# Performance work log

Measured on AMD Instinct MI355X. Metric: run time of the kernel, lower is better.

## Reference

```python
"""One layer of a hybrid decoder trunk with two parallel token mixers and 16 prepended meta tokens.

Forgetting attention (FoX) and a causal Conformer convolution module read the same
RMS-normalised input. Each branch is projected back to D_MODEL, the two branches are
merged by per-channel sigmoid gates computed from that input, and one output projection
follows. A squared-ReLU MLP and a final RMSNorm come after. The meta tokens are dropped
from the output.

Inputs:  x (BATCH, SEQ, D_MODEL) float32, plus per-layer parameters stacked over DEPTH.
Output:  (BATCH, SEQ, D_MODEL).
"""
import jax, jax.numpy as jnp
from jax import lax
import numpy as np

D_MODEL = 1024
BATCH = 16
SEQ = 2048
DEPTH = 1

N_META = 16
N_HEADS = 16
HEAD_DIM = 64
D_ATTN = N_HEADS * HEAD_DIM
D_CONV = D_MODEL
CONV_WIDTH = 31
D_FF = 4 * D_MODEL
Q_BLOCK = 128
RMS_EPS = 1e-6
LN_EPS = 1e-5

PART_SIZES = [D_ATTN, D_ATTN, D_ATTN, N_HEADS, 2 * D_CONV, D_MODEL, D_MODEL]
PART_OFFSETS = [int(o) for o in np.cumsum([0] + PART_SIZES)]
N_IN = PART_OFFSETS[-1]


def rms_norm(x, g):
    xf = x.astype(jnp.float32)
    y = xf * lax.rsqrt(jnp.mean(xf * xf, axis=-1, keepdims=True) + RMS_EPS)
    return (y * g.astype(jnp.float32)).astype(x.dtype)


def layer_norm(x, g, b):
    xf = x.astype(jnp.float32)
    mu = jnp.mean(xf, axis=-1, keepdims=True)
    xc = xf - mu
    var = jnp.mean(xc * xc, axis=-1, keepdims=True)
    y = xc * lax.rsqrt(var + LN_EPS) * g.astype(jnp.float32) + b.astype(jnp.float32)
    return y.astype(x.dtype)


def forgetting_attention(q, k, v, fg_logit):
    """FoX attention. q,k,v: (B,T,H,Dh); fg_logit: (B,T,H).
    logit[t,s] = q_t.k_s/sqrt(Dh) + sum_{s<j<=t} log f_j, with s <= t.
    Query blocks: the meta tokens form their own leading block [0, N_META), then
    Q_BLOCK-sized blocks of real positions; block [q0,q1) reads keys [0,q1)."""
    T = q.shape[1]
    scale = HEAD_DIM ** -0.5
    log_f = jax.nn.log_sigmoid(fg_logit.astype(jnp.float32))
    cum = jnp.transpose(jnp.cumsum(log_f, axis=1), (0, 2, 1))
    starts = [0] + list(range(N_META, T, Q_BLOCK))
    ends = starts[1:] + [T]
    outs = []
    for q0, q1 in zip(starts, ends):
        s = jnp.einsum('bqhd,bkhd->bhqk', q[:, q0:q1], k[:, :q1]).astype(jnp.float32) * scale
        s = s + cum[:, :, q0:q1, None] - cum[:, :, None, :q1]
        causal = jnp.arange(q0, q1)[:, None] >= jnp.arange(q1)[None, :]
        s = jnp.where(causal, s, -jnp.inf)
        p = jax.nn.softmax(s, axis=-1).astype(v.dtype)
        outs.append(jnp.einsum('bhqk,bkhd->bqhd', p, v[:, :q1]))
    return jnp.concatenate(outs, axis=1)


def causal_depthwise_conv(u, w, b):
    """u: (B,T,C); w: (CONV_WIDTH, C); y[t] = sum_j w[j] * u[t-(W-1)+j] + b."""
    C = u.shape[-1]
    y = lax.conv_general_dilated(
        u, w[:, None, :].astype(u.dtype), window_strides=(1,),
        padding=((CONV_WIDTH - 1, 0),), dimension_numbers=('NWC', 'WIO', 'NWC'),
        feature_group_count=C)
    return y + b.astype(u.dtype)


def setup_inputs(seed: int = 0) -> dict:
    key = jax.random.key(seed)
    ks = jax.random.split(key, 20)
    nrm = lambda k, shape, fan_in: jax.random.normal(k, shape, jnp.float32) * (fan_in ** -0.5)
    gain = lambda k, shape: 1.0 + 0.02 * jax.random.normal(k, shape, jnp.float32)
    small = lambda k, shape: 0.02 * jax.random.normal(k, shape, jnp.float32)
    return {
        "x": jax.random.normal(ks[0], (BATCH, SEQ, D_MODEL), jnp.float32),
        "meta_tokens": jax.random.normal(ks[1], (N_META, D_MODEL), jnp.float32),
        "norm_mix_gain": gain(ks[2], (DEPTH, D_MODEL)),
        "w_in": nrm(ks[3], (DEPTH, D_MODEL, N_IN), D_MODEL),
        "b_forget": jax.random.uniform(ks[4], (DEPTH, N_HEADS), jnp.float32, 1.0, 6.0),
        "w_attn_out": nrm(ks[5], (DEPTH, D_ATTN, D_MODEL), D_ATTN),
        "b_glu": small(ks[6], (DEPTH, 2 * D_CONV)),
        "conv_dw_w": nrm(ks[7], (DEPTH, CONV_WIDTH, D_CONV), CONV_WIDTH),
        "conv_dw_b": small(ks[8], (DEPTH, D_CONV)),
        "conv_ln_gain": gain(ks[9], (DEPTH, D_CONV)),
        "conv_ln_bias": small(ks[10], (DEPTH, D_CONV)),
        "w_conv_out": nrm(ks[11], (DEPTH, D_CONV, D_MODEL), D_CONV),
        "b_conv_out": small(ks[12], (DEPTH, D_MODEL)),
        "w_out": nrm(ks[13], (DEPTH, D_MODEL, D_MODEL), D_MODEL),
        "norm_mlp_gain": gain(ks[14], (DEPTH, D_MODEL)),
        "w_mlp_up": nrm(ks[15], (DEPTH, D_MODEL, D_FF), D_MODEL),
        "w_mlp_down": nrm(ks[16], (DEPTH, D_FF, D_MODEL), D_FF),
        "final_norm_gain": gain(ks[17], (D_MODEL,)),
    }


def reference(x, meta_tokens, norm_mix_gain, w_in, b_forget, w_attn_out, b_glu,
              conv_dw_w, conv_dw_b, conv_ln_gain, conv_ln_bias, w_conv_out, b_conv_out,
              w_out, norm_mlp_gain, w_mlp_up, w_mlp_down, final_norm_gain):
    B = x.shape[0]
    meta = jnp.broadcast_to(meta_tokens[None].astype(x.dtype), (B, N_META, D_MODEL))
    h_res = jnp.concatenate([meta, x], axis=1)
    T = h_res.shape[1]
    o = PART_OFFSETS
    for l in range(DEPTH):
        hn = rms_norm(h_res, norm_mix_gain[l])
        w_l = w_in[l]
        part = lambda i: hn @ w_l[:, o[i]:o[i + 1]]
        q = part(0).reshape(B, T, N_HEADS, HEAD_DIM)
        k = part(1).reshape(B, T, N_HEADS, HEAD_DIM)
        v = part(2).reshape(B, T, N_HEADS, HEAD_DIM)
        fg = part(3) + b_forget[l]
        glu_in = part(4) + b_glu[l]
        gate_attn = jax.nn.sigmoid(part(5))
        gate_conv = jax.nn.sigmoid(part(6))

        a = forgetting_attention(q, k, v, fg).reshape(B, T, D_ATTN) @ w_attn_out[l]

        u = glu_in[..., :D_CONV] * jax.nn.sigmoid(glu_in[..., D_CONV:])
        c = causal_depthwise_conv(u, conv_dw_w[l], conv_dw_b[l])
        c = jax.nn.silu(layer_norm(c, conv_ln_gain[l], conv_ln_bias[l]))
        c = c @ w_conv_out[l] + b_conv_out[l]

        h_res = h_res + (gate_attn * a + gate_conv * c) @ w_out[l]

        hn = rms_norm(h_res, norm_mlp_gain[l])
        h_res = h_res + jnp.square(jax.nn.relu(hn @ w_mlp_up[l])) @ w_mlp_down[l]
    y = rms_norm(h_res, final_norm_gain)
    return y[:, N_META:]
```

## Files before the change

### kernel.hip

```cpp
#include <hip/hip_runtime.h>
#include <hip/hip_cooperative_groups.h>
#include <cstdio>
#include <cstdint>
namespace cg = cooperative_groups;
namespace pg8 {
#define PG8_LAS __attribute__((address_space(3)))
typedef unsigned short bf16_t;
typedef short bf16x8 __attribute__((ext_vector_type(8)));
typedef float f32x4 __attribute__((ext_vector_type(4)));
typedef unsigned u32x4 __attribute__((ext_vector_type(4)));
constexpr int BM = 256, BK = 64, HALF = 128, HTB = HALF * BK * 2  , STAGE_BYTES = 8 * HTB, NXCD = 8, WGM = 8;

__host__ __device__ __forceinline__ int lds_byte(int r, int c) { const int st = (r >> 4) * 2 + (c >> 5), rr = r & 15, cc = c & 31, ob = rr * 64 + cc * 2; return st * 1024 + (ob ^ (((ob >> 9) & 1) << 5)); }
__host__ __device__ __forceinline__ void stage_rc(int b, int& R, int& C) { const int st = b / 1024, sb = b % 1024, swz = sb ^ (((sb >> 9) & 1) << 5); R = (st >> 1) * 16 + swz / 64; C = (st & 1) * 32 + (swz % 64) / 2; }
__host__ __device__ __forceinline__ int perm32(int rho) { const int n = rho >> 4, i = rho & 15; return 8 * (i >> 2) + 4 * n + (i & 3); }

struct Unit { int pm, pn; };
struct Gemm { const bf16_t* A; const bf16_t* Bt; int M, N, K; };

struct StaticOrder {
    int nM, nN, nwg, G, c;
    __host__ __device__ void init(int M, int N, int G_, int c_) { nM = M / BM; nN = N / BM; nwg = nM * nN; G = G_; c = c_; }
    __host__ __device__ bool next(int i, Unit& u) const {
        const long L = (long)i * G + c; if (L >= nwg) return false;
        int wgid = (int)L; { const int q = nwg / NXCD, r = nwg % NXCD, xcd = wgid % NXCD, off = wgid / NXCD; wgid = (xcd < r ? xcd * (q + 1) : r * (q + 1) + (xcd - r) * q) + off; }
        const int nig = WGM * nN, gid = wgid / nig, fm = gid * WGM, gsz = (nM - fm) < WGM ? (nM - fm) : WGM;
        u.pm = fm + ((wgid % nig) % gsz); u.pn = (wgid % nig) / gsz; return true;
    }
    __device__ __forceinline__ void a_ready(const Unit&) const {}
    __device__ __forceinline__ void done(const Unit&) const {}
};

__device__ __forceinline__ unsigned cvt_pk_bf16(float lo, float hi) { unsigned r; asm volatile("v_cvt_pk_bf16_f32 %0, %1, %2" : "=v"(r) : "v"(lo), "v"(hi)); return r; }
typedef unsigned u32x2 __attribute__((ext_vector_type(2)));
__device__ __forceinline__ float sigmoid_f(float x) { return __builtin_amdgcn_rcpf(1.0f + __builtin_amdgcn_exp2f(-1.4426950408889634f * x)); }

struct GemmPlain { const bf16_t* A; const bf16_t* Bt; int K;
    __device__ __forceinline__ const char* a_ptr(const Unit& u) const { return (const char*)A + (size_t)u.pm * (size_t)(BM * 2) * K; }
    __device__ __forceinline__ const char* b_ptr(const Unit& u) const { return (const char*)Bt + (size_t)u.pn * (size_t)(BM * 2) * K; } };
struct GemmBranch { const bf16_t* A0; const bf16_t* A1; const bf16_t* B0; const bf16_t* B1; int K;
    __device__ __forceinline__ const char* a_ptr(const Unit& u) const { return (const char*)(u.pn < 4 ? A0 : A1) + (size_t)u.pm * (size_t)(BM * 2) * K; }
    __device__ __forceinline__ const char* b_ptr(const Unit& u) const { return (const char*)(u.pn < 4 ? B0 : B1) + (size_t)(u.pn & 3) * (size_t)(BM * 2) * K; } };

struct InProjOrder {
    StaticOrder so;
    __device__ void init(int M, int N, int G_, int c_) { so.init(M, N, G_, c_); }
    __device__ bool next(int i, Unit& u) const {
        const long L = (long)i * so.G + so.c;
        if (L < so.nwg) return so.next(i, u);
        const int e = (int)(L - so.nwg); if (e >= 16) return false;
        u.pm = so.nM; u.pn = 4 + e; return true;
    }
    __device__ __forceinline__ void a_ready(const Unit&) const {}
    __device__ __forceinline__ void done(const Unit&) const {}
};

struct EpiInProj {
    static constexpr bool PERM = true, AFTER_DRAIN = false;
    bf16_t *Q, *Kb, *Vb, *Ub, *GA, *GC; const float* bglu; float c2;
    __device__ __forceinline__ void operator()(const f32x4 (&acc)[2][2][4][2], const Unit& u, int wr, int wc, int fr, int fq) const {
        const int row0 = u.pm * BM + wr * 64 + fr; const int pn = u.pn;
        if (pn >= 12 && pn < 20) {
            const int ch0 = (pn - 12) * 128 + wc * 32 + 8 * fq;
            f32x4 ba[2], bb[2];
#pragma unroll
            for (int n = 0; n < 2; ++n) { ba[n] = *(const f32x4*)(bglu + ch0 + 4 * n); bb[n] = *(const f32x4*)(bglu + 1024 + ch0 + 4 * n); }
#pragma unroll
            for (int ai = 0; ai < 2; ++ai)
#pragma unroll
                for (int m = 0; m < 4; ++m) {
                    bf16_t* rowp = Ub + (size_t)(row0 + ai * HALF + m * 16) * 1024 + ch0;
                    float o[8];
#pragma unroll
                    for (int n = 0; n < 2; ++n)
#pragma unroll
                        for (int e = 0; e < 4; ++e) { const float a = acc[ai][0][m][n][e] + ba[n][e], b = acc[ai][1][m][n][e] + bb[n][e]; o[4 * n + e] = a * sigmoid_f(b); }
                    u32x4 w; w.x = cvt_pk_bf16(o[0], o[1]); w.y = cvt_pk_bf16(o[2], o[3]); w.z = cvt_pk_bf16(o[4], o[5]); w.w = cvt_pk_bf16(o[6], o[7]);
                    *(u32x4*)rowp = w;
                }
            return;
        }
        bf16_t* base; int colt; float sc = 1.f; bool sg = false;
        if (pn < 4) { base = Q; colt = pn * BM; sc = c2; }
        else if (pn < 8) { base = Kb; colt = (pn - 4) * BM; }
        else if (pn < 12) { base = Vb; colt = (pn - 8) * BM; }
        else if (pn < 24) { base = GA; colt = (pn - 20) * BM; sg = true; }
        else { base = GC; colt = (pn - 24) * BM; sg = true; }
        const int col0 = colt + wc * 32 + 8 * fq;
#pragma unroll
        for (int ai = 0; ai < 2; ++ai)
#pragma unroll
            for (int m = 0; m < 4; ++m) { bf16_t* rowp = base + (size_t)(row0 + ai * HALF + m * 16) * 1024 + col0;
#pragma unroll
                for (int bj = 0; bj < 2; ++bj) { f32x4 v0 = acc[ai][bj][m][0], v1 = acc[ai][bj][m][1];
                    if (sg) {
#pragma unroll
                        for (int e = 0; e < 4; ++e) { v0[e] = sigmoid_f(v0[e]); v1[e] = sigmoid_f(v1[e]); } }
                    else { v0 = v0 * sc; v1 = v1 * sc; }
                    u32x4 w; w.x = cvt_pk_bf16(v0[0], v0[1]); w.y = cvt_pk_bf16(v0[2], v0[3]); w.z = cvt_pk_bf16(v1[0], v1[1]); w.w = cvt_pk_bf16(v1[2], v1[3]);
                    *(u32x4*)(rowp + bj * HALF) = w; } }
    }
};

__device__ __forceinline__ float bf_lo(unsigned w) { return __uint_as_float(w << 16); }
__device__ __forceinline__ float bf_hi(unsigned w) { return __uint_as_float(w & 0xffff0000u); }

struct EpiBranch {
    static constexpr bool PERM = true, AFTER_DRAIN = false;
    bf16_t* MM; const bf16_t *GA, *GC; const float* bc;
    __device__ __forceinline__ void operator()(const f32x4 (&acc)[2][2][4][2], const Unit& u, int wr, int wc, int fr, int fq) const {
        const int row0 = u.pm * BM + wr * 64 + fr; const bool cv = u.pn >= 4;
        const bf16_t* G = cv ? GC : GA; const int gcol0 = (u.pn & 3) * BM + wc * 32 + 8 * fq; const int ocol0 = u.pn * BM + wc * 32 + 8 * fq;
        f32x4 bv[2][2];
#pragma unroll
        for (int bj = 0; bj < 2; ++bj)
#pragma unroll
            for (int n = 0; n < 2; ++n) bv[bj][n] = cv ? *(const f32x4*)(bc + gcol0 + bj * HALF + 4 * n) : (f32x4){0.f, 0.f, 0.f, 0.f};
#pragma unroll
        for (int ai = 0; ai < 2; ++ai)
#pragma unroll
            for (int m = 0; m < 4; ++m) { const size_t r = (size_t)(row0 + ai * HALF + m * 16);
#pragma unroll
                for (int bj = 0; bj < 2; ++bj) {
                    const u32x4 g = *(const u32x4*)(G + r * 1024 + gcol0 + bj * HALF);
                    const f32x4 v0 = acc[ai][bj][m][0] + bv[bj][0], v1 = acc[ai][bj][m][1] + bv[bj][1];
                    u32x4 w;
                    w.x = cvt_pk_bf16(v0[0] * bf_lo(g.x), v0[1] * bf_hi(g.x)); w.y = cvt_pk_bf16(v0[2] * bf_lo(g.y), v0[3] * bf_hi(g.y));
                    w.z = cvt_pk_bf16(v1[0] * bf_lo(g.z), v1[1] * bf_hi(g.z)); w.w = cvt_pk_bf16(v1[2] * bf_lo(g.w), v1[3] * bf_hi(g.w));
                    *(u32x4*)(MM + r * 2048 + ocol0 + bj * HALF) = w; } }
    }
};

template <bool WRITE_XN> struct EpiResid {
    static constexpr bool PERM = false, AFTER_DRAIN = false;
    const float* base; float* out; float* ss; bf16_t* XN; const float* gain;
    __device__ __forceinline__ void operator()(const f32x4 (&acc)[2][2][4][2], const Unit& u, int wr, int wc, int fr, int fq) const {
        const int col0 = u.pn * BM + wc * 32 + 4 * fq;
        f32x4 gv[2][2];
        if (WRITE_XN) {
#pragma unroll
            for (int bj = 0; bj < 2; ++bj)
#pragma unroll
                for (int n = 0; n < 2; ++n) gv[bj][n] = *(const f32x4*)(gain + col0 + bj * HALF + n * 16);
        }
#pragma unroll
        for (int ai = 0; ai < 2; ++ai)
#pragma unroll
            for (int m = 0; m < 4; ++m) { const int r = u.pm * BM + ai * HALF + wr * 64 + m * 16 + fr; const size_t off = (size_t)r * 1024 + col0; float sq = 0.f;
#pragma unroll
                for (int bj = 0; bj < 2; ++bj)
#pragma unroll
                    for (int n = 0; n < 2; ++n) { const size_t o = off + bj * HALF + n * 16; const f32x4 h = *(const f32x4*)(base + o) + acc[ai][bj][m][n];
                        *(f32x4*)(out + o) = h; sq += (h[0] * h[0] + h[1] * h[1]) + (h[2] * h[2] + h[3] * h[3]);
                        if (WRITE_XN) { const f32x4 y = h * gv[bj][n]; u32x2 w; w.x = cvt_pk_bf16(y[0], y[1]); w.y = cvt_pk_bf16(y[2], y[3]); *(u32x2*)(XN + o) = w; } }
                sq += __shfl_xor(sq, 16); sq += __shfl_xor(sq, 32);
                if (fq == 0) atomicAdd(ss + r, sq); }
    }
};

struct EpiUp {
    static constexpr bool PERM = true, AFTER_DRAIN = false;
    bf16_t* H; const float* ss; float eps;
    __device__ __forceinline__ void operator()(const f32x4 (&acc)[2][2][4][2], const Unit& u, int wr, int wc, int fr, int fq) const {
        const int row0 = u.pm * BM + wr * 64 + fr; const int col0 = u.pn * BM + wc * 32 + 8 * fq;
#pragma unroll
        for (int ai = 0; ai < 2; ++ai)
#pragma unroll
            for (int m = 0; m < 4; ++m) { const int r = row0 + ai * HALF + m * 16; const float r2 = 1.0f / (ss[r] * (1.0f / 1024.0f) + eps);
                bf16_t* rowp = H + (size_t)r * 4096 + col0;
#pragma unroll
                for (int bj = 0; bj < 2; ++bj) { f32x4 v0 = acc[ai][bj][m][0], v1 = acc[ai][bj][m][1];
#pragma unroll
                    for (int e = 0; e < 4; ++e) { const float a = fmaxf(v0[e], 0.f), b = fmaxf(v1[e], 0.f); v0[e] = a * a * r2; v1[e] = b * b * r2; }
                    u32x4 w; w.x = cvt_pk_bf16(v0[0], v0[1]); w.y = cvt_pk_bf16(v0[2], v0[3]); w.z = cvt_pk_bf16(v1[0], v1[1]); w.w = cvt_pk_bf16(v1[2], v1[3]);
                    *(u32x4*)(rowp + bj * HALF) = w; } }
    }
};

template <class Epi, class Sched, class GG, bool ALIGN_EPI = false, bool SP2 = false>
__device__ __forceinline__ void gemm_phase(PG8_LAS unsigned char* lds, const GG g, const Sched& S, const Epi& E) {
    int tid_ = threadIdx.x; asm volatile("" : "+v"(tid_));
    const int tid = tid_, wid = __builtin_amdgcn_readfirstlane(tid >> 6), lane = tid & 63, wr = wid >> 2, wc = wid & 3, fr = lane & 15, fq = lane >> 4;
    const int K = g.K, nt = K / BK;
    unsigned voffA[2], voffB[2];
#pragma unroll
    for (int i = 0; i < 2; ++i) { int R, C; stage_rc(tid * 16 + i * 8192, R, C); const int Rb = Epi::PERM ? ((R & ~31) + perm32(R & 31)) : R;
        voffA[i] = (unsigned)(R * K + C) * 2u; voffB[i] = (unsigned)(Rb * K + C) * 2u; }
    const size_t kstep = (size_t)(BK * 2);
    const size_t hstep = (size_t)HALF * K * 2;
    const unsigned ldsw = (unsigned)wid * 1024u;
    const int aoff = lds_byte(wr * 64 + fr, fq * 8), boff = lds_byte(wc * 32 + fr, fq * 8);
#define PG8_SA(b, h) (((b) * 2 + (h)) * HTB)
#define PG8_SB(b, h) ((4 + (b) * 2 + (h)) * HTB)
#define PG8_STAGE(bufoff, gbase, voff) do { _Pragma("unroll") for (int _i = 0; _i < 2; ++_i) \
        __builtin_amdgcn_global_load_lds((const unsigned*)((const char*)(gbase) + (voff)[_i]), (PG8_LAS unsigned*)(lds + (bufoff) + ldsw + _i * 8192), 16, 0, 0); } while (0)
#define PG8_LDA(dst, b, h) do { _Pragma("unroll") for (int m = 0; m < 4; ++m) _Pragma("unroll") for (int k = 0; k < 2; ++k) dst[m][k] = *(const PG8_LAS bf16x8*)(lds + PG8_SA(b, h) + aoff + m * 2048 + k * 1024); } while (0)
#define PG8_LDB(dst, b, h) do { _Pragma("unroll") for (int n = 0; n < 2; ++n) _Pragma("unroll") for (int k = 0; k < 2; ++k) dst[n][k] = *(const PG8_LAS bf16x8*)(lds + PG8_SB(b, h) + boff + n * 2048 + k * 1024); } while (0)
#define PG8_MMA(ai, bj, At, Bt) do { __builtin_amdgcn_s_setprio(1); _Pragma("unroll") for (int m = 0; m < 4; ++m) _Pragma("unroll") for (int n = 0; n < 2; ++n) _Pragma("unroll") for (int k = 0; k < 2; ++k) \
        acc[ai][bj][m][n] = __builtin_amdgcn_mfma_f32_16x16x32_bf16(Bt[n][k], At[m][k], acc[ai][bj][m][n], 0, 0, 0); __builtin_amdgcn_s_setprio(0); } while (0)
#define PG8_WAIT_V(n) asm volatile("s_waitcnt vmcnt(" #n ")" ::: "memory")
#define PG8_WAIT_L(n) asm volatile("s_waitcnt lgkmcnt(" #n ")" ::: "memory")
#define PG8_BAR __builtin_amdgcn_s_barrier()
#define PG8_SCHED __builtin_amdgcn_sched_barrier(0)
    Unit cur, nxt; int ui = 0;
    if (!S.next(0, cur)) return;
    f32x4 acc[2][2][4][2];
#pragma unroll
    for (int a = 0; a < 2; ++a)
#pragma unroll
        for (int b = 0; b < 2; ++b)
#pragma unroll
            for (int m = 0; m < 4; ++m)
#pragma unroll
                for (int n = 0; n < 2; ++n) acc[a][b][m][n] = (f32x4){0.f, 0.f, 0.f, 0.f};
    bf16x8 At[4][2], B0[2][2], B1[2][2];
    const char* cA = g.a_ptr(cur); const char* cB = g.b_ptr(cur);
    S.a_ready(cur);
    if constexpr (SP2) {
        PG8_STAGE(PG8_SB(0, 0), cB, voffB); PG8_STAGE(PG8_SB(0, 1), cB + hstep, voffB); PG8_STAGE(PG8_SA(0, 0), cA, voffA); PG8_STAGE(PG8_SA(0, 1), cA + hstep, voffA);
        if (wr == 1) PG8_BAR;
        PG8_WAIT_V(2); PG8_BAR;
        PG8_STAGE(PG8_SB(1, 0), cB + kstep, voffB); PG8_STAGE(PG8_SA(1, 0), cA + kstep, voffA); PG8_STAGE(PG8_SB(1, 1), cB + hstep + kstep, voffB);
        PG8_WAIT_V(6); PG8_BAR;
    } else {
        PG8_STAGE(PG8_SB(0, 0), cB, voffB); PG8_STAGE(PG8_SA(0, 0), cA, voffA); PG8_STAGE(PG8_SB(0, 1), cB + hstep, voffB); PG8_STAGE(PG8_SA(0, 1), cA + hstep, voffA);
        if (wr == 1) PG8_BAR;
        PG8_WAIT_V(4); PG8_BAR;
        PG8_STAGE(PG8_SB(1, 0), cB + kstep, voffB); PG8_STAGE(PG8_SA(1, 0), cA + kstep, voffA); PG8_STAGE(PG8_SB(1, 1), cB + hstep + kstep, voffB);
        PG8_WAIT_V(6); PG8_BAR;
    }
    for (;;) {
        const bool has_next = S.next(ui + 1, nxt);
        const char* nA = has_next ? g.a_ptr(nxt) : cA; const char* nB = has_next ? g.b_ptr(nxt) : cB;
        for (int t = 0; t < nt; t += 2) {
            const bool last = (t == nt - 2);
            const char* a1 = cA + (size_t)(t + 1) * kstep;
            const char* a2 = last ? nA : cA + (size_t)(t + 2) * kstep; const char* b2 = last ? nB : cB + (size_t)(t + 2) * kstep;
            const char* a3 = a2 + kstep; const char* b3 = b2 + kstep;
            if (last && has_next) S.a_ready(nxt);
            if constexpr (SP2) {
            PG8_LDB(B0, 0, 0); PG8_LDB(B1, 0, 1); PG8_SCHED; PG8_LDA(At, 0, 0); PG8_STAGE(PG8_SA(1, 1), a1 + hstep, voffA);
            PG8_WAIT_V(8); PG8_WAIT_L(0); PG8_BAR; PG8_MMA(0, 0, At, B0); PG8_MMA(0, 1, At, B1); PG8_BAR; PG8_SCHED;
            PG8_LDA(At, 0, 1); PG8_STAGE(PG8_SB(0, 0), b2, voffB); PG8_STAGE(PG8_SB(0, 1), b2 + hstep, voffB); PG8_STAGE(PG8_SA(0, 0), a2, voffA);
            PG8_WAIT_V(8); PG8_WAIT_L(0); PG8_BAR; PG8_MMA(1, 0, At, B0); PG8_MMA(1, 1, At, B1); PG8_BAR; PG8_SCHED;
            PG8_LDB(B0, 1, 0); PG8_LDB(B1, 1, 1); PG8_SCHED; PG8_LDA(At, 1, 0); PG8_STAGE(PG8_SA(0, 1), a2 + hstep, voffA);
            PG8_WAIT_V(8); PG8_WAIT_L(0); PG8_BAR; PG8_MMA(0, 0, At, B0); PG8_MMA(0, 1, At, B1); PG8_BAR; PG8_SCHED;
            PG8_LDA(At, 1, 1); PG8_STAGE(PG8_SB(1, 0), b3, voffB); PG8_STAGE(PG8_SB(1, 1), b3 + hstep, voffB); PG8_STAGE(PG8_SA(1, 0), a3, voffA);
            PG8_WAIT_V(8); PG8_WAIT_L(0); PG8_BAR; PG8_MMA(1, 0, At, B0); PG8_MMA(1, 1, At, B1); PG8_BAR; PG8_SCHED;
            } else {
            PG8_LDB(B0, 0, 0); PG8_SCHED; PG8_LDA(At, 0, 0); PG8_STAGE(PG8_SA(1, 1), a1 + hstep, voffA);
            PG8_WAIT_L(8); PG8_BAR; PG8_WAIT_L(0); PG8_MMA(0, 0, At, B0); PG8_BAR; PG8_SCHED;
            PG8_LDB(B1, 0, 1); PG8_STAGE(PG8_SB(0, 0), b2, voffB);
            PG8_BAR; PG8_WAIT_L(0); PG8_MMA(0, 1, At, B1); PG8_BAR;
            PG8_LDA(At, 0, 1); PG8_STAGE(PG8_SA(0, 0), a2, voffA);
            PG8_BAR; PG8_WAIT_L(0); PG8_MMA(1, 0, At, B0); PG8_BAR; PG8_SCHED;
            PG8_STAGE(PG8_SB(0, 1), b2 + hstep, voffB);
            PG8_WAIT_V(6); PG8_BAR; PG8_MMA(1, 1, At, B1); PG8_BAR;
            PG8_LDB(B0, 1, 0); PG8_SCHED; PG8_LDA(At, 1, 0); PG8_STAGE(PG8_SA(0, 1), a2 + hstep, voffA);
            PG8_WAIT_L(8); PG8_BAR; PG8_WAIT_L(0); PG8_MMA(0, 0, At, B0); PG8_BAR; PG8_SCHED;
            PG8_LDB(B1, 1, 1); PG8_STAGE(PG8_SB(1, 0), b3, voffB);
            PG8_BAR; PG8_WAIT_L(0); PG8_MMA(0, 1, At, B1); PG8_BAR;
            PG8_LDA(At, 1, 1); PG8_STAGE(PG8_SA(1, 0), a3, voffA);
            PG8_BAR; PG8_WAIT_L(0); PG8_MMA(1, 0, At, B0); PG8_BAR; PG8_SCHED;
            PG8_STAGE(PG8_SB(1, 1), b3 + hstep, voffB);
            PG8_WAIT_V(6); PG8_BAR; PG8_MMA(1, 1, At, B1); PG8_BAR;
            }
        }
        if constexpr (ALIGN_EPI) { if (wr == 0) PG8_BAR; }
        if constexpr (!Epi::AFTER_DRAIN) { E(acc, cur, wr, wc, fr, fq); S.done(cur); }
        if (!has_next) break;
#pragma unroll
        for (int a = 0; a < 2; ++a)
#pragma unroll
            for (int b = 0; b < 2; ++b)
#pragma unroll
                for (int m = 0; m < 4; ++m)
#pragma unroll
                    for (int n = 0; n < 2; ++n) acc[a][b][m][n] = (f32x4){0.f, 0.f, 0.f, 0.f};
        cur = nxt; cA = nA; cB = nB; ++ui;
        if constexpr (ALIGN_EPI) { if (wr == 1) PG8_BAR; }
    }
    PG8_WAIT_V(0);
    if constexpr (!ALIGN_EPI) { if (wr == 0) PG8_BAR; }
    PG8_BAR;
    if constexpr (Epi::AFTER_DRAIN) { E.fused(acc, cur, wr, wc, fr, fq, lds, wid, lane); S.done(cur); }
#undef PG8_SA
#undef PG8_SB
#undef PG8_STAGE
#undef PG8_LDA
#undef PG8_LDB
#undef PG8_MMA
#undef PG8_WAIT_V
#undef PG8_WAIT_L
#undef PG8_BAR
#undef PG8_SCHED
}
}
constexpr int BATCH = 16, SEQ = 2048, DM = 1024, NMETA = 16, NH = 16, HD = 64, DFF = 4096, CW = 31;
constexpr int MR = BATCH * SEQ;
constexpr int MROWS = MR + 256;
constexpr int NIN_SRC = 7184;
constexpr int NIN = 7168;
constexpr float RMS_EPS = 1e-6f, LN_EPS = 1e-5f;
constexpr float LOG2E = 1.4426950408889634f;
constexpr float C2 = 0.125f * LOG2E;

constexpr size_t MiB = 1u << 20;
constexpr size_t WS_SS1 = 0, WS_SS2 = 131072;
constexpr size_t WS_WIN = 1 * MiB;
constexpr size_t WS_WA = 15 * MiB, WS_WC = 17 * MiB;
constexpr size_t WS_WO2 = 19 * MiB;
constexpr size_t WS_WUP = 23 * MiB;
constexpr size_t WS_WDN = 31 * MiB;
constexpr size_t WS_LOGF = 39 * MiB;
constexpr size_t ACT_R = (size_t)MROWS * 1024 * 2;
constexpr size_t WS_XN = 42 * MiB;
constexpr size_t WS_Q = WS_XN + ACT_R, WS_K = WS_Q + ACT_R, WS_V = WS_K + ACT_R, WS_U = WS_V + ACT_R, WS_GA = WS_U + ACT_R, WS_GC = WS_GA + ACT_R;
constexpr size_t WS_END = WS_GC + ACT_R;
constexpr size_t WS_MM = WS_K;
constexpr size_t WS_H = WS_Q;
static_assert((size_t)MR * 2048 * 2 <= 2 * ACT_R && (size_t)MR * 4096 * 2 <= 4 * ACT_R, "overlays");
static_assert(WS_LOGF + (size_t)MROWS * 64 <= WS_XN, "logf fits");

constexpr int LDS_BYTES = 147456;
constexpr int NWAVES = 8;

#define LAS __attribute__((address_space(3)))
typedef unsigned short bf16;
typedef float f32x4 __attribute__((ext_vector_type(4)));
typedef float f32x2 __attribute__((ext_vector_type(2)));
typedef float f32x16 __attribute__((ext_vector_type(16)));
typedef short bf16x8 __attribute__((ext_vector_type(8)));
typedef short s16x4 __attribute__((ext_vector_type(4)));
typedef unsigned u32x4 __attribute__((ext_vector_type(4)));
typedef unsigned u32x2 __attribute__((ext_vector_type(2)));
using pg8::cvt_pk_bf16;
using pg8::sigmoid_f;

__device__ __forceinline__ float wave_sum(float v) {
#pragma unroll
    for (int o = 1; o < 64; o <<= 1) v += __shfl_xor(v, o);
    return v;
}

__device__ __forceinline__ void transpose_item(const float* W, int ldw, int k0, int srcc0, bf16* WT, int ldt, int dstr0, int dup, LAS float* scr, int lane) {
#pragma unroll 8
    for (int i = 0; i < 32; ++i) { const int kk = 2 * i + (lane >> 5); scr[kk * 33 + (lane & 31)] = W[(size_t)(k0 + kk) * ldw + srcc0 + (lane & 31)]; }
    asm volatile("s_waitcnt lgkmcnt(0)" ::: "memory");
    const int c = lane & 7;
#pragma unroll
    for (int j = 0; j < 4; ++j) { const int n = (lane >> 3) + 8 * j; const LAS float* s = scr + (8 * c) * 33 + n;
        u32x4 o; o.x = cvt_pk_bf16(s[0 * 33], s[1 * 33]); o.y = cvt_pk_bf16(s[2 * 33], s[3 * 33]); o.z = cvt_pk_bf16(s[4 * 33], s[5 * 33]); o.w = cvt_pk_bf16(s[6 * 33], s[7 * 33]);
        bf16* dst = WT + (size_t)(dstr0 + n) * ldt + k0 + 8 * c;
        *(u32x4*)dst = o; if (dup) *(u32x4*)(dst + dup) = o; }
    asm volatile("s_waitcnt lgkmcnt(0)" ::: "memory");
}
__device__ __forceinline__ int win_src_col(int n) {
    if (n < 3072) return n;
    if (n < 5120) { const int j = (n - 3072) >> 8, r = (n - 3072) & 255; return 3088 + (r < 128 ? 128 * j + r : 1024 + 128 * j + (r - 128)); }
    return n + 16;
}

struct Ptrs {
    const float *x, *meta, *g_mix, *w_in, *b_forget, *w_attn_out, *b_glu, *conv_w, *conv_b, *ln_g, *ln_b, *w_conv_out, *b_conv_out, *w_out, *g_mlp, *w_up, *w_down, *g_final;
    float* out; unsigned char* ws;
};

__device__ __forceinline__ void p0_prologue(const Ptrs& P, LAS unsigned char* lds, int bid, int G) {
    int tid = threadIdx.x; asm volatile("" : "+v"(tid)); const int lane = tid & 63, wave = __builtin_amdgcn_readfirstlane(tid >> 6);
    LAS float* scr = (LAS float*)(lds + wave * 8704);
    LAS float* wfg = (LAS float*)(lds + 69632);
    unsigned char* ws = P.ws;
    const int gw = bid * NWAVES + wave, NGW = G * NWAVES;
    for (int idx = tid; idx < 16 * 1024; idx += NWAVES * 64) { const int k = idx >> 4, h = idx & 15; wfg[h * 1024 + k] = P.w_in[(size_t)k * NIN_SRC + 3072 + h]; }
    { float* ss = (float*)(ws + WS_SS1); for (int i = bid * 512 + tid; i < 2 * MR; i += G * 512) ss[i] = 0.f; }
    constexpr int I_IN = 16 * (NIN / 32), I_SQ = 16 * 32, I_UP = 16 * 128, I_DN = 64 * 32;
    constexpr int NITEMS = I_IN + 3 * I_SQ + I_UP + I_DN;
    for (int it = gw; it < NITEMS; it += NGW) {
        int r = it;
        if (r < I_IN) { const int nb = r % (NIN / 32), kb = r / (NIN / 32); transpose_item(P.w_in, NIN_SRC, 64 * kb, win_src_col(32 * nb), (bf16*)(ws + WS_WIN), 1024, 32 * nb, 0, scr, lane); continue; } r -= I_IN;
        if (r < I_SQ) { const int nb = r % 32, kb = r / 32; transpose_item(P.w_attn_out, 1024, 64 * kb, 32 * nb, (bf16*)(ws + WS_WA), 1024, 32 * nb, 0, scr, lane); continue; } r -= I_SQ;
        if (r < I_SQ) { const int nb = r % 32, kb = r / 32; transpose_item(P.w_conv_out, 1024, 64 * kb, 32 * nb, (bf16*)(ws + WS_WC), 1024, 32 * nb, 0, scr, lane); continue; } r -= I_SQ;
        if (r < I_SQ) { const int nb = r % 32, kb = r / 32; transpose_item(P.w_out, 1024, 64 * kb, 32 * nb, (bf16*)(ws + WS_WO2), 2048, 32 * nb, 1024, scr, lane); continue; } r -= I_SQ;
        if (r < I_UP) { const int nb = r % 128, kb = r / 128; transpose_item(P.w_up, 4096, 64 * kb, 32 * nb, (bf16*)(ws + WS_WUP), 1024, 32 * nb, 0, scr, lane); continue; } r -= I_UP;
        { const int nb = r % 32, kb = r / 32; transpose_item(P.w_down, 1024, 64 * kb, 32 * nb, (bf16*)(ws + WS_WDN), 4096, 32 * nb, 0, scr, lane); }
    }
    __syncthreads();
    bf16* XN = (bf16*)(ws + WS_XN); float* logf = (float*)(ws + WS_LOGF);
    f32x4 gq[4];
#pragma unroll
    for (int j = 0; j < 4; ++j) gq[j] = *((const f32x4*)P.g_mix + lane + 64 * j);
    const int hsel = ((lane >> 5) & 1) * 8 + ((lane >> 4) & 1) * 4 + ((lane >> 3) & 1) * 2 + ((lane >> 2) & 1);
    const float bfg = P.b_forget[hsel];
    for (int m = gw; m < MROWS; m += NGW) {
        u32x2* o8 = (u32x2*)(XN + (size_t)m * 1024) + lane;
        if (m >= MR + NMETA) {
#pragma unroll
            for (int j = 0; j < 4; ++j) o8[64 * j] = (u32x2){0u, 0u};
            continue;
        }
        const float* src = (m < MR) ? P.x + (size_t)m * 1024 : P.meta + (size_t)(m - MR) * 1024;
        f32x4 v[4]; float s2 = 0.f;
#pragma unroll
        for (int j = 0; j < 4; ++j) { v[j] = *((const f32x4*)src + lane + 64 * j); s2 += (v[j].x * v[j].x + v[j].y * v[j].y) + (v[j].z * v[j].z + v[j].w * v[j].w); }
        const float rstd = 1.0f / sqrtf(wave_sum(s2) * (1.0f / 1024.0f) + RMS_EPS);
#pragma unroll
        for (int j = 0; j < 4; ++j) { v[j] = v[j] * rstd * gq[j]; u32x2 w; w.x = cvt_pk_bf16(v[j].x, v[j].y); w.y = cvt_pk_bf16(v[j].z, v[j].w); o8[64 * j] = w; }
        float p[16];
#pragma unroll
        for (int h = 0; h < 16; ++h) { float a = 0.f;
#pragma unroll
            for (int j = 0; j < 4; ++j) { const f32x4 w = *((const LAS f32x4*)(wfg + h * 1024) + lane + 64 * j); a += (v[j].x * w.x + v[j].y * w.y) + (v[j].z * w.z + v[j].w * w.w); }
            p[h] = a; }
#pragma unroll
        for (int i = 0; i < 8; ++i) { const bool up = (lane & 32) != 0; const float mine = up ? p[i + 8] : p[i], other = up ? p[i] : p[i + 8]; p[i] = mine + __shfl_xor(other, 32); }
#pragma unroll
        for (int i = 0; i < 4; ++i) { const bool up = (lane & 16) != 0; const float mine = up ? p[i + 4] : p[i], other = up ? p[i] : p[i + 4]; p[i] = mine + __shfl_xor(other, 16); }
#pragma unroll
        for (int i = 0; i < 2; ++i) { const bool up = (lane & 8) != 0; const float mine = up ? p[i + 2] : p[i], other = up ? p[i] : p[i + 2]; p[i] = mine + __shfl_xor(other, 8); }
        { const bool up = (lane & 4) != 0; const float mine = up ? p[1] : p[0], other = up ? p[0] : p[1]; p[0] = mine + __shfl_xor(other, 4); }
        float tot = p[0]; tot += __shfl_xor(tot, 2); tot += __shfl_xor(tot, 1);
        if ((lane & 3) == 0) { const float z = tot + bfg; logf[(size_t)m * 16 + hsel] = fminf(z, 0.f) - log1pf(expf(-fabsf(z))); }
    }
}

namespace att {
constexpr int KS = 144, VS = 192;
constexpr int L_K = 0, L_V = 2 * 64 * KS, L_CUM = L_V + 2 * 64 * VS, L_WS = L_CUM + 2304 * 4, L_OST = L_WS + 8 * 256, L_END = L_OST + 8 * 4096;
static_assert(L_END <= 131072, "attention LDS");
constexpr float NEG = -1.0e30f;
__device__ __forceinline__ s16x4 vtr(const LAS unsigned char* p) { typedef short v4i16_t __attribute__((ext_vector_type(4))); return __builtin_bit_cast(s16x4, __builtin_amdgcn_ds_read_tr16_b64_v4i16((LAS v4i16_t*)p)); }

__device__ __forceinline__ void attn_bh(LAS unsigned char* lds, int bh, bf16* QO, const bf16* Kg, const bf16* Vg, const float* logf) {
    int tid = threadIdx.x; asm volatile("" : "+v"(tid)); const int lane = tid & 63, wid = __builtin_amdgcn_readfirstlane(tid >> 6);
    const int b = bh >> 4, h = bh & 15, r32 = lane & 31, hi = lane >> 5;
    LAS float* cum = (LAS float*)(lds + L_CUM);
    LAS float* wsc = (LAS float*)(lds + L_WS) + wid * 64;
    LAS bf16* stg = (LAS bf16*)(lds + L_OST) + wid * 2048;
    {
        LAS float* wtot = (LAS float*)(lds + L_WS);
        float mv = (lane < 16) ? logf[(size_t)(MR + lane) * 16 + h] : 0.f;
#pragma unroll
        for (int d = 1; d < 16; d <<= 1) { const float y = __shfl_up(mv, d); if (lane >= d) mv += y; }
        const float metaTot = __shfl(mv, 15);
        if (wid == 0 && lane < 16) cum[lane] = mv * LOG2E;
        const float* lf = logf + ((size_t)b * SEQ + 4 * tid) * 16 + h;
        const float a0 = lf[0], a1 = a0 + lf[16], a2 = a1 + lf[32], a3 = a2 + lf[48];
        float xs = a3;
#pragma unroll
        for (int d = 1; d < 64; d <<= 1) { const float y = __shfl_up(xs, d); if (lane >= d) xs += y; }
        if (lane == 63) wtot[wid] = xs;
        __syncthreads();
        float off = metaTot + (xs - a3);
        for (int w = 0; w < wid; ++w) off += wtot[w];
        *(LAS f32x4*)(cum + 16 + 4 * tid) = (f32x4){(off + a0) * LOG2E, (off + a1) * LOG2E, (off + a2) * LOG2E, (off + a3) * LOG2E};
        __syncthreads();
    }
    const size_t rowb = (size_t)b * SEQ;
    const int ldrow = tid >> 3, ldch = tid & 7;
    const int vlane = ((lane >> 4) & 1) * 32 + (lane & 3) * 8 + (4 * hi + ((lane & 15) >> 2)) * VS;
    for (int qb = 0; qb < SEQ / 256; ++qb) {
        const int q0 = qb * 256 + wid * 32, qpos = q0 + r32;
        bf16* Qw = QO + (rowb + qpos) * 1024 + h * 64;
        bf16x8 qr[4];
#pragma unroll
        for (int d0 = 0; d0 < 4; ++d0) qr[d0] = *(const bf16x8*)(Qw + d0 * 16 + hi * 8);
        const float cq = cum[16 + qpos];
        float mrun = NEG, lrun = 0.f; f32x16 o0, o1;
#pragma unroll
        for (int r = 0; r < 16; ++r) { o0[r] = 0.f; o1[r] = 0.f; }
        const int NT = 4 * qb + 5, ti_max = 4 * qb + (wid >> 1) + 1;
        u32x4 kreg, vreg;
        if (ldrow < NMETA) { kreg = *(const u32x4*)(Kg + (size_t)(MR + ldrow) * 1024 + h * 64 + ldch * 8); vreg = *(const u32x4*)(Vg + (size_t)(MR + ldrow) * 1024 + h * 64 + ldch * 8); }
        else { kreg = (u32x4){0u, 0u, 0u, 0u}; vreg = kreg; }
        *(LAS u32x4*)(lds + L_K + ldrow * KS + ldch * 16) = kreg; *(LAS u32x4*)(lds + L_V + ldrow * VS + ldch * 16) = vreg;
        __syncthreads();
        for (int ti = 0; ti < NT; ++ti) {
            if (ti + 1 < NT) { const size_t gr = (rowb + 64 * ti + ldrow) * 1024 + h * 64 + ldch * 8; kreg = *(const u32x4*)(Kg + gr); vreg = *(const u32x4*)(Vg + gr); }
            if (ti <= ti_max) {
                const LAS unsigned char* Kb = lds + L_K + (ti & 1) * 64 * KS; const LAS unsigned char* Vb = lds + L_V + (ti & 1) * 64 * VS;
                f32x16 p0, p1;
#pragma unroll
                for (int r = 0; r < 16; ++r) { p0[r] = 0.f; p1[r] = 0.f; }
#pragma unroll
                for (int d0 = 0; d0 < 4; ++d0) {
                    const bf16x8 ka = *(const LAS bf16x8*)(Kb + r32 * KS + d0 * 32 + hi * 16);
                    const bf16x8 kb2 = *(const LAS bf16x8*)(Kb + (32 + r32) * KS + d0 * 32 + hi * 16);
                    p0 = __builtin_amdgcn_mfma_f32_32x32x16_bf16(ka, qr[d0], p0, 0, 0, 0);
                    p1 = __builtin_amdgcn_mfma_f32_32x32x16_bf16(kb2, qr[d0], p1, 0, 0, 0);
                }
                const int tb = (ti == 0) ? 0 : 16 + 64 * (ti - 1);
#pragma unroll
                for (int g = 0; g < 4; ++g) { const f32x4 c0 = *(const LAS f32x4*)(cum + tb + 8 * g + 4 * hi), c1 = *(const LAS f32x4*)(cum + tb + 32 + 8 * g + 4 * hi);
#pragma unroll
                    for (int e = 0; e < 4; ++e) { p0[4 * g + e] += cq - c0[e]; p1[4 * g + e] += cq - c1[e]; } }
                if (ti == 0) {
#pragma unroll
                    for (int r = 0; r < 16; ++r) { if (r >= 8) p0[r] = NEG; p1[r] = NEG; }
                } else if (ti == ti_max) {
                    const int kb0 = 64 * (ti - 1) + 4 * hi;
#pragma unroll
                    for (int r = 0; r < 16; ++r) { const int kv = kb0 + (r & 3) + 8 * (r >> 2); if (kv > qpos) p0[r] = NEG; if (kv + 32 > qpos) p1[r] = NEG; }
                }
                float mx = fmaxf(p0[0], p1[0]);
#pragma unroll
                for (int r = 1; r < 16; ++r) mx = fmaxf(mx, fmaxf(p0[r], p1[r]));
                mx = fmaxf(mx, __shfl_xor(mx, 32));
                const float mn = fmaxf(mrun, mx), alpha = __builtin_amdgcn_exp2f(mrun - mn); mrun = mn;
                float rs = 0.f;
#pragma unroll
                for (int r = 0; r < 16; ++r) { p0[r] = __builtin_amdgcn_exp2f(p0[r] - mn); p1[r] = __builtin_amdgcn_exp2f(p1[r] - mn); rs += p0[r] + p1[r]; }
                lrun = lrun * alpha + rs;
                if (__any(alpha != 1.0f)) {
                    if (hi == 0) wsc[r32] = alpha;
#pragma unroll
                    for (int g = 0; g < 4; ++g) { const f32x4 a = *(const LAS f32x4*)(wsc + 8 * g + 4 * hi);
#pragma unroll
                        for (int e = 0; e < 4; ++e) { o0[4 * g + e] *= a[e]; o1[4 * g + e] *= a[e]; } }
                }
                bf16x8 pw[4];
                { u32x4 w;
                  w.x = cvt_pk_bf16(p0[0], p0[1]); w.y = cvt_pk_bf16(p0[2], p0[3]); w.z = cvt_pk_bf16(p0[4], p0[5]); w.w = cvt_pk_bf16(p0[6], p0[7]); pw[0] = __builtin_bit_cast(bf16x8, w);
                  w.x = cvt_pk_bf16(p0[8], p0[9]); w.y = cvt_pk_bf16(p0[10], p0[11]); w.z = cvt_pk_bf16(p0[12], p0[13]); w.w = cvt_pk_bf16(p0[14], p0[15]); pw[1] = __builtin_bit_cast(bf16x8, w);
                  w.x = cvt_pk_bf16(p1[0], p1[1]); w.y = cvt_pk_bf16(p1[2], p1[3]); w.z = cvt_pk_bf16(p1[4], p1[5]); w.w = cvt_pk_bf16(p1[6], p1[7]); pw[2] = __builtin_bit_cast(bf16x8, w);
                  w.x = cvt_pk_bf16(p1[8], p1[9]); w.y = cvt_pk_bf16(p1[10], p1[11]); w.z = cvt_pk_bf16(p1[12], p1[13]); w.w = cvt_pk_bf16(p1[14], p1[15]); pw[3] = __builtin_bit_cast(bf16x8, w); }
#pragma unroll
                for (int j = 0; j < 4; ++j) {
                    const LAS unsigned char* vp = Vb + vlane + 16 * j * VS;
                    const s16x4 a0 = vtr(vp), a1 = vtr(vp + 8 * VS), b0 = vtr(vp + 64), b1 = vtr(vp + 8 * VS + 64);
                    const bf16x8 vf0 = (bf16x8){a0[0], a0[1], a0[2], a0[3], a1[0], a1[1], a1[2], a1[3]};
                    const bf16x8 vf1 = (bf16x8){b0[0], b0[1], b0[2], b0[3], b1[0], b1[1], b1[2], b1[3]};
                    o0 = __builtin_amdgcn_mfma_f32_32x32x16_bf16(pw[j], vf0, o0, 0, 0, 0);
                    o1 = __builtin_amdgcn_mfma_f32_32x32x16_bf16(pw[j], vf1, o1, 0, 0, 0);
                }
            }
            if (ti + 1 < NT) { const int nb = (ti + 1) & 1; *(LAS u32x4*)(lds + L_K + nb * 64 * KS + ldrow * KS + ldch * 16) = kreg; *(LAS u32x4*)(lds + L_V + nb * 64 * VS + ldrow * VS + ldch * 16) = vreg; }
            __syncthreads();
        }
        lrun += __shfl_xor(lrun, 32);
        if (hi == 0) wsc[32 + r32] = 1.0f / lrun;
#pragma unroll
        for (int g = 0; g < 4; ++g) { const f32x4 il = *(const LAS f32x4*)(wsc + 32 + 8 * g + 4 * hi);
#pragma unroll
            for (int e = 0; e < 4; ++e) { const int r = 4 * g + e, orow = 8 * g + 4 * hi + e;
                stg[orow * 64 + r32] = (bf16)(cvt_pk_bf16(o0[r] * il[e], 0.f) & 0xffffu);
                stg[orow * 64 + 32 + r32] = (bf16)(cvt_pk_bf16(o1[r] * il[e], 0.f) & 0xffffu); } }
#pragma unroll
        for (int i = 0; i < 4; ++i) { const int row = i * 8 + (lane >> 3), ch = lane & 7; const u32x4 v = *(const LAS u32x4*)(stg + row * 64 + ch * 8);
            *(u32x4*)(QO + (rowb + q0 + row) * 1024 + h * 64 + ch * 8) = v; }
    }
    __syncthreads();
}
}

__device__ __forceinline__ void conv_tile(LAS unsigned char* lds, int tile, const bf16* U, const float* cw, const float* cb, const float* lng, const float* lnb, bf16* OUT) {
    int tid = threadIdx.x; asm volatile("" : "+v"(tid)); const int lane = tid & 63, wid = __builtin_amdgcn_readfirstlane(tid >> 6);
    const int b = tile >> 4, s0 = (tile & 15) * 128, ch = 2 * tid;
    LAS float* ct = (LAS float*)lds;
    f32x2 w[CW];
#pragma unroll
    for (int j = 0; j < CW; ++j) w[j] = *(const f32x2*)(cw + j * 1024 + ch);
    const f32x2 bias = *(const f32x2*)(cb + ch);
    f32x2 win[46];
    const unsigned* U32 = (const unsigned*)U;
#pragma unroll
    for (int i = 0; i < 30; ++i) {
        unsigned v = 0u;
        if (s0 == 0) { if (i >= 14) v = U32[(size_t)(MR + i - 14) * 512 + tid]; }
        else v = U32[((size_t)b * SEQ + s0 - 30 + i) * 512 + tid];
        win[i] = (f32x2){pg8::bf_lo(v), pg8::bf_hi(v)};
    }
#pragma unroll 1
    for (int chunk = 0; chunk < 8; ++chunk) {
        const size_t rbase = (size_t)b * SEQ + s0 + chunk * 16;
#pragma unroll
        for (int i = 0; i < 16; ++i) { const unsigned v = U32[(rbase + i) * 512 + tid]; win[30 + i] = (f32x2){pg8::bf_lo(v), pg8::bf_hi(v)}; }
#pragma unroll
        for (int i = 0; i < 16; ++i) {
            f32x2 a = bias;
#pragma unroll
            for (int j = 0; j < CW; ++j) a = __builtin_elementwise_fma(w[j], win[i + j], a);
            *(LAS f32x2*)(ct + i * 1024 + ch) = a;
        }
#pragma unroll
        for (int i = 0; i < 30; ++i) win[i] = win[i + 16];
        __syncthreads();
#pragma unroll 1
        for (int rr = 0; rr < 2; ++rr) {
            const int row = 2 * wid + rr;
            f32x4 x[4]; float s = 0.f;
#pragma unroll
            for (int j = 0; j < 4; ++j) { x[j] = *((const LAS f32x4*)(ct + row * 1024) + lane + 64 * j); s += (x[j].x + x[j].y) + (x[j].z + x[j].w); }
            const float mean = wave_sum(s) * (1.0f / 1024.0f); float q = 0.f;
#pragma unroll
            for (int j = 0; j < 4; ++j) { x[j] = x[j] - mean; q += (x[j].x * x[j].x + x[j].y * x[j].y) + (x[j].z * x[j].z + x[j].w * x[j].w); }
            const float rstd = 1.0f / sqrtf(wave_sum(q) * (1.0f / 1024.0f) + LN_EPS);
            u32x2* o8 = (u32x2*)(OUT + (rbase + row) * 1024) + lane;
#pragma unroll
            for (int j = 0; j < 4; ++j) { const f32x4 g = *((const f32x4*)lng + lane + 64 * j), bb = *((const f32x4*)lnb + lane + 64 * j);
                f32x4 y = x[j] * rstd * g + bb;
#pragma unroll
                for (int e = 0; e < 4; ++e) y[e] = y[e] * sigmoid_f(y[e]);
                u32x2 wv; wv.x = cvt_pk_bf16(y.x, y.y); wv.y = cvt_pk_bf16(y.z, y.w); o8[64 * j] = wv; }
        }
        __syncthreads();
    }
}

__global__ void __launch_bounds__(NWAVES * 64, 2) fox_fwd(Ptrs P) {
    extern __shared__ __attribute__((aligned(16))) unsigned char lds_raw[];
    LAS unsigned char* lds = (LAS unsigned char*)lds_raw;
    cg::grid_group grid = cg::this_grid();
    const int bid = blockIdx.x, G = gridDim.x;
    unsigned char* ws = P.ws;
    bf16* XN = (bf16*)(ws + WS_XN); bf16* Qb = (bf16*)(ws + WS_Q); bf16* Kb = (bf16*)(ws + WS_K); bf16* Vb = (bf16*)(ws + WS_V); bf16* Ub = (bf16*)(ws + WS_U);
    bf16* GA = (bf16*)(ws + WS_GA); bf16* GC = (bf16*)(ws + WS_GC); bf16* MM = (bf16*)(ws + WS_MM); bf16* Hb = (bf16*)(ws + WS_H);
    float* ss1 = (float*)(ws + WS_SS1); float* ss2 = (float*)(ws + WS_SS2); float* logf = (float*)(ws + WS_LOGF);

    p0_prologue(P, lds, bid, G);
    grid.sync();
    {
        pg8::GemmPlain g{XN, (const bf16*)(ws + WS_WIN), 1024}; pg8::InProjOrder S; S.init(MR, NIN, G, bid);
        pg8::EpiInProj E{Qb, Kb, Vb, Ub, GA, GC, P.b_glu, C2};
        pg8::gemm_phase<pg8::EpiInProj, pg8::InProjOrder, pg8::GemmPlain, true, true>(lds, g, S, E);
    }
    grid.sync();
    for (int bh = bid; bh < BATCH * NH; bh += G) att::attn_bh(lds, bh, Qb, Kb, Vb, logf);
    for (int t = bid; t < MR / 128; t += G) conv_tile(lds, t, Ub, P.conv_w, P.conv_b, P.ln_g, P.ln_b, XN);
    grid.sync();
    {
        pg8::GemmBranch g{Qb, XN, (const bf16*)(ws + WS_WA), (const bf16*)(ws + WS_WC), 1024}; pg8::StaticOrder S; S.init(MR, 2048, G, bid);
        pg8::EpiBranch E{MM, GA, GC, P.b_conv_out};
        pg8::gemm_phase<pg8::EpiBranch, pg8::StaticOrder, pg8::GemmBranch, true, true>(lds, g, S, E);
    }
    grid.sync();
    {
        pg8::GemmPlain g{MM, (const bf16*)(ws + WS_WO2), 2048}; pg8::StaticOrder S; S.init(MR, 1024, G, bid);
        pg8::EpiResid<true> E{P.x, P.out, ss1, XN, P.g_mlp};
        pg8::gemm_phase<pg8::EpiResid<true>, pg8::StaticOrder, pg8::GemmPlain, true, true>(lds, g, S, E);
    }
    grid.sync();
    {
        pg8::GemmPlain g{XN, (const bf16*)(ws + WS_WUP), 1024}; pg8::StaticOrder S; S.init(MR, DFF, G, bid);
        pg8::EpiUp E{Hb, ss1, RMS_EPS};
        pg8::gemm_phase<pg8::EpiUp, pg8::StaticOrder, pg8::GemmPlain, true, true>(lds, g, S, E);
    }
    grid.sync();
    {
        pg8::GemmPlain g{Hb, (const bf16*)(ws + WS_WDN), DFF}; pg8::StaticOrder S; S.init(MR, 1024, G, bid);
        pg8::EpiResid<false> E{P.out, P.out, ss2, nullptr, nullptr};
        pg8::gemm_phase<pg8::EpiResid<false>, pg8::StaticOrder, pg8::GemmPlain, true, true>(lds, g, S, E);
    }
    grid.sync();
    {
        int tid = threadIdx.x; asm volatile("" : "+v"(tid)); const int lane = tid & 63, wave = __builtin_amdgcn_readfirstlane(tid >> 6);
        const int gw = bid * NWAVES + wave, NGW = G * NWAVES;
        f32x4 gf[4];
#pragma unroll
        for (int j = 0; j < 4; ++j) gf[j] = *((const f32x4*)P.g_final + lane + 64 * j);
        for (int m = gw; m < MR; m += NGW) {
            f32x4* row = (f32x4*)(P.out + (size_t)m * 1024) + lane; const float rstd = 1.0f / sqrtf(ss2[m] * (1.0f / 1024.0f) + RMS_EPS);
#pragma unroll
            for (int j = 0; j < 4; ++j) row[64 * j] = row[64 * j] * rstd * gf[j];
        }
    }
}

extern "C" void kernel_launch(void* const* d_in, const int* in_sizes, int n_in, void* d_out, int out_size, void* d_ws, size_t ws_size, hipStream_t stream) {
    static int grid = 0;
    if (grid == 0) {
        if (n_in != 18 || in_sizes[0] != MR * DM || out_size != MR * DM || ws_size < WS_END) { fprintf(stderr, "kernel_launch: unexpected shapes (n_in %d, in0 %d, out %d, ws %zu need %zu)\n", n_in, n_in > 0 ? in_sizes[0] : -1, out_size, ws_size, (size_t)WS_END); grid = -1; return; }
        int dev = 0, cus = 0, per_cu = 0;
        if (hipGetDevice(&dev) != hipSuccess || hipDeviceGetAttribute(&cus, hipDeviceAttributeMultiprocessorCount, dev) != hipSuccess) { grid = -1; return; }
        if (hipFuncSetAttribute((const void*)fox_fwd, hipFuncAttributeMaxDynamicSharedMemorySize, LDS_BYTES) != hipSuccess) { fprintf(stderr, "kernel_launch: hipFuncSetAttribute failed\n"); grid = -1; return; }
        if (hipOccupancyMaxActiveBlocksPerMultiprocessor(&per_cu, (const void*)fox_fwd, NWAVES * 64, LDS_BYTES) != hipSuccess || per_cu < 1) { fprintf(stderr, "kernel_launch: occupancy query failed (%d)\n", per_cu); (void)hipGetLastError(); per_cu = 1; }
        grid = cus * (per_cu > 1 ? 1 : per_cu);
        if (grid > 256) grid = 256;
    }
    if (grid < 0) return;
    Ptrs p{};
    const float** f = (const float**)&p;
    for (int i = 0; i < 18; ++i) f[i] = (const float*)d_in[i];
    p.out = (float*)d_out; p.ws = (unsigned char*)d_ws;
    void* args[] = {&p};
    hipError_t e = hipLaunchCooperativeKernel((const void*)fox_fwd, dim3(grid), dim3(NWAVES * 64), args, LDS_BYTES, stream);
    if (e != hipSuccess) fprintf(stderr, "kernel_launch: cooperative launch failed: %s (grid %d)\n", hipGetErrorString(e), grid);
}
```

Before: 1.871 ms.

## Replace cooperative grid syncs with hierarchical per-XCD atomic barrier

Replaces the six grid.sync() calls between fused phases with a custom two-level barrier. Workgroups first arrive on a per-XCD counter, and only the last arriver on each XCD increments a top-level counter and waits for the global generation. This cuts cross-die atomic traffic and the latency of each barrier. It adds spin loops with timeouts and relies on counters in workspace being zeroed by block 0 before the first grid.sync, so correctness of memory ordering across XCDs is a risk.

```diff
diff --git a/kernel.hip b/kernel.hip
--- a/kernel.hip
+++ b/kernel.hip
@@ -307,6 +307,7 @@
 
 constexpr size_t MiB = 1u << 20;
 constexpr size_t WS_SS1 = 0, WS_SS2 = 131072;
+constexpr size_t WS_BAR = 524288;
 constexpr size_t WS_WIN = 1 * MiB;
 constexpr size_t WS_WA = 15 * MiB, WS_WC = 17 * MiB;
 constexpr size_t WS_WO2 = 19 * MiB;
@@ -607,6 +608,74 @@
     }
 }
 
+#define XB_TMO      128
+#define XB_XCNT(j)  (256  + 64 * (j))
+#define XB_XSUB(j)  (1280 + 64 * (j))
+#define XB_XGEN(j)  (2304 + 64 * (j))
+#define XB_TOP      3328
+#define XB_TOPGEN   3392
+#define XCD_BAR_WORDS 3456
+#define XB_SPIN_CAP (1u << 18)
+
+__device__ __forceinline__ unsigned xb_ld(unsigned* p)              { return __hip_atomic_load(p, __ATOMIC_RELAXED, __HIP_MEMORY_SCOPE_AGENT); }
+__device__ __forceinline__ unsigned xb_add(unsigned* p, unsigned v) { return __hip_atomic_fetch_add(p, v, __ATOMIC_RELAXED, __HIP_MEMORY_SCOPE_AGENT); }
+__device__ __forceinline__ unsigned xb_xcc_id() { return (unsigned)__builtin_amdgcn_s_getreg((3 << 11) | 20) & 0xFu; }
+#define XB_SPIN(cond, bar) do { unsigned _sp = 0; while (cond) { __builtin_amdgcn_s_sleep(1); \
+    if ((++_sp & 255u) == 0u) { if (xb_ld(&(bar)[XB_TMO])) break; if (_sp > XB_SPIN_CAP) { atomicAdd(&(bar)[XB_TMO], 1u); break; } } } } while (0)
+
+struct XcdBarrier {
+    unsigned* bar; unsigned x;
+    volatile LAS unsigned* st;
+};
+
+__device__ __forceinline__ XcdBarrier xcd_barrier_post(unsigned* bar, volatile LAS unsigned* st) {
+    XcdBarrier b; b.bar = bar; b.x = xb_xcc_id(); b.st = st;
+    if (threadIdx.x == 0) (void)xb_add(&bar[XB_XCNT(b.x)], 1u);
+    return b;
+}
+__device__ __forceinline__ void xcd_barrier_complete(unsigned* bar, unsigned x, unsigned& nloc, unsigned& nx) {
+    const unsigned G = gridDim.x * gridDim.y * gridDim.z;
+    unsigned sum, cnt, mine, sp = 0u;
+    for (;;) {
+        sum = 0u; cnt = 0u; mine = 0u;
+#pragma unroll
+        for (unsigned j = 0; j < 16; ++j) { const unsigned c = xb_ld(&bar[XB_XCNT(j)]); sum += c; cnt += (c > 0u) ? 1u : 0u; mine = (j == x) ? c : mine; }
+        if (sum == G) break;
+        __builtin_amdgcn_s_sleep(1);
+        if ((++sp & 255u) == 0u) { if (xb_ld(&bar[XB_TMO])) break; if (sp > XB_SPIN_CAP) { atomicAdd(&bar[XB_TMO], 1u); break; } }
+    }
+    nloc = mine > 0u ? mine : 1u; nx = cnt > 0u ? cnt : 1u;
+}
+
+__device__ __forceinline__ void xcd_barrier(const XcdBarrier& b) {
+    asm volatile("s_waitcnt vmcnt(0)" ::: "memory");
+    __syncthreads();
+    if (threadIdx.x == 0) {
+        unsigned* bar = b.bar;
+        __builtin_amdgcn_s_waitcnt(0);
+        unsigned nloc = b.st[0], nx = b.st[1];
+        if (nloc == 0u) { xcd_barrier_complete(bar, b.x, nloc, nx); b.st[0] = nloc; b.st[1] = nx; }
+        const unsigned old = xb_add(&bar[XB_XSUB(b.x)], 1u);
+        const unsigned gen = old / nloc;
+        if (old + 1u == (gen + 1u) * nloc) {
+            __builtin_amdgcn_fence(__ATOMIC_RELEASE, "agent");
+            asm volatile("s_waitcnt vmcnt(0)" ::: "memory");
+            const unsigned og = xb_add(&bar[XB_TOP], 1u);
+            const unsigned tg = og / nx;
+            if (og + 1u == (tg + 1u) * nx) xb_add(&bar[XB_TOPGEN], 1u);
+            else XB_SPIN(xb_ld(&bar[XB_TOPGEN]) == tg, bar);
+            __builtin_amdgcn_fence(__ATOMIC_ACQUIRE, "agent");
+            xb_add(&bar[XB_XGEN(b.x)], 1u);
+            asm volatile("s_waitcnt vmcnt(0)" ::: "memory");
+        } else {
+            XB_SPIN(xb_ld(&bar[XB_XGEN(b.x)]) == gen, bar);
+            __builtin_amdgcn_fence(__ATOMIC_ACQUIRE, "agent");
+            asm volatile("s_waitcnt vmcnt(0)" ::: "memory");
+        }
+    }
+    __syncthreads();
+}
+
 __global__ void __launch_bounds__(NWAVES * 64, 2) fox_fwd(Ptrs P) {
     extern __shared__ __attribute__((aligned(16))) unsigned char lds_raw[];
     LAS unsigned char* lds = (LAS unsigned char*)lds_raw;
@@ -617,41 +686,45 @@
     bf16* GA = (bf16*)(ws + WS_GA); bf16* GC = (bf16*)(ws + WS_GC); bf16* MM = (bf16*)(ws + WS_MM); bf16* Hb = (bf16*)(ws + WS_H);
     float* ss1 = (float*)(ws + WS_SS1); float* ss2 = (float*)(ws + WS_SS2); float* logf = (float*)(ws + WS_LOGF);
 
+    volatile LAS unsigned* bst = (volatile LAS unsigned*)(lds + 140000);
+    if (threadIdx.x == 0) { bst[0] = 0u; bst[1] = 0u; }
+    if (bid == 0) { unsigned* bw = (unsigned*)(ws + WS_BAR); for (int i = threadIdx.x; i < XCD_BAR_WORDS; i += NWAVES * 64) bw[i] = 0u; }
     p0_prologue(P, lds, bid, G);
     grid.sync();
+    const XcdBarrier xbar = xcd_barrier_post((unsigned*)(ws + WS_BAR), bst);
     {
         pg8::GemmPlain g{XN, (const bf16*)(ws + WS_WIN), 1024}; pg8::InProjOrder S; S.init(MR, NIN, G, bid);
         pg8::EpiInProj E{Qb, Kb, Vb, Ub, GA, GC, P.b_glu, C2};
         pg8::gemm_phase<pg8::EpiInProj, pg8::InProjOrder, pg8::GemmPlain, true, true>(lds, g, S, E);
     }
-    grid.sync();
+    xcd_barrier(xbar);
     for (int bh = bid; bh < BATCH * NH; bh += G) att::attn_bh(lds, bh, Qb, Kb, Vb, logf);
     for (int t = bid; t < MR / 128; t += G) conv_tile(lds, t, Ub, P.conv_w, P.conv_b, P.ln_g, P.ln_b, XN);
-    grid.sync();
+    xcd_barrier(xbar);
     {
         pg8::GemmBranch g{Qb, XN, (const bf16*)(ws + WS_WA), (const bf16*)(ws + WS_WC), 1024}; pg8::StaticOrder S; S.init(MR, 2048, G, bid);
         pg8::EpiBranch E{MM, GA, GC, P.b_conv_out};
         pg8::gemm_phase<pg8::EpiBranch, pg8::StaticOrder, pg8::GemmBranch, true, true>(lds, g, S, E);
     }
-    grid.sync();
+    xcd_barrier(xbar);
     {
         pg8::GemmPlain g{MM, (const bf16*)(ws + WS_WO2), 2048}; pg8::StaticOrder S; S.init(MR, 1024, G, bid);
         pg8::EpiResid<true> E{P.x, P.out, ss1, XN, P.g_mlp};
         pg8::gemm_phase<pg8::EpiResid<true>, pg8::StaticOrder, pg8::GemmPlain, true, true>(lds, g, S, E);
     }
-    grid.sync();
+    xcd_barrier(xbar);
     {
         pg8::GemmPlain g{XN, (const bf16*)(ws + WS_WUP), 1024}; pg8::StaticOrder S; S.init(MR, DFF, G, bid);
         pg8::EpiUp E{Hb, ss1, RMS_EPS};
         pg8::gemm_phase<pg8::EpiUp, pg8::StaticOrder, pg8::GemmPlain, true, true>(lds, g, S, E);
     }
-    grid.sync();
+    xcd_barrier(xbar);
     {
         pg8::GemmPlain g{Hb, (const bf16*)(ws + WS_WDN), DFF}; pg8::StaticOrder S; S.init(MR, 1024, G, bid);
         pg8::EpiResid<false> E{P.out, P.out, ss2, nullptr, nullptr};
         pg8::gemm_phase<pg8::EpiResid<false>, pg8::StaticOrder, pg8::GemmPlain, true, true>(lds, g, S, E);
     }
-    grid.sync();
+    xcd_barrier(xbar);
     {
         int tid = threadIdx.x; asm volatile("" : "+v"(tid)); const int lane = tid & 63, wave = __builtin_amdgcn_readfirstlane(tid >> 6);
         const int gw = bid * NWAVES + wave, NGW = G * NWAVES;
```

Result: faster. 1.725 ms (-7.8%).
